# Performance work log

Measured on AMD Instinct MI355X. Metric: run time of the kernel, lower is better.

The kernel has to match this reference:

```python
"""One inference step of a hybrid autoregressive decoder (Hymba-style parallel head groups, DeepNorm post-LN).

Per layer (residual stream x, which in post-LN is already a LayerNorm output):
  p = x @ w_in, columns split into [q | k | v | a | g]
  group A (8 heads x 128): LongNet dilated causal sliding-window attention with no positional encoding.
    Every head attends under each (window, dilation) pattern (128,1), (512,4), (2048,16) to the keys
    at distances 0, d, 2d, ..., window behind it (gathered by stride); the three outputs are combined
    weighted by their softmax denominators.
  group B (1024 channels): Conformer convolution module: GLU(a, g) -> causal depthwise conv (width 31)
    -> LayerNorm over channels -> swish; its final pointwise projection is the B rows of w_out.
  z = [A | B] @ w_out ;  h = LN1(alpha*x + z) ;  y = LN2(alpha*h + relu(h @ w_up)^2 @ w_down)

Inputs:
  x_prompt (BATCH, SEQ, D_MODEL), x_sample (DEC_BATCH, DEC_SEQ, D_MODEL)
  cache_k, cache_v (DEPTH, DEC_BATCH, NB, 8, 128), NB = min(2048, PAST_LEN): K/V rows of the last NB positions
  state_conv (DEPTH, DEC_BATCH, 30, 1024): last 30 GLU outputs (depthwise-conv inputs)
Returns the tuple
  (y_prompt (BATCH, SEQ, D_MODEL),
   y_sample (DEC_BATCH, DEC_SEQ, D_MODEL),
   k_win_prompt, v_win_prompt (DEPTH, BATCH, min(2048, SEQ), 8, 128),
   conv_prompt (DEPTH, BATCH, 30, 1024),
   k_win_sample, v_win_sample (DEPTH, DEC_BATCH, NB, 8, 128)  [updated rolling window buffers],
   conv_sample (DEPTH, DEC_BATCH, 30, 1024))
"""
import jax, jax.numpy as jnp
from jax import lax

D_MODEL = 2048
BATCH = 4
SEQ = 2048
DEPTH = 1
DEC_BATCH = 8
DEC_SEQ = 8
PAST_LEN = 16384

N_HEADS_A = 8
HEAD_DIM = 128
D_ATTN = N_HEADS_A * HEAD_DIM
D_CONV = D_MODEL - D_ATTN
CONV_WIDTH = 31
DILATED_PATTERNS = ((128, 1), (512, 4), (2048, 16))
MAX_WINDOW = max(w for w, _ in DILATED_PATTERNS)
BAND_BLOCK = 128
D_FF = 4 * D_MODEL
D_IN = 3 * D_ATTN + 2 * D_CONV
LN_EPS = 1e-5
DN_ALPHA = (2 * DEPTH) ** 0.25
DN_BETA = (8 * DEPTH) ** -0.25
ATTN_SCALE = HEAD_DIM ** -0.5


def layer_norm(x, g, b):
    xf = x.astype(jnp.float32)
    mu = jnp.mean(xf, axis=-1, keepdims=True)
    var = jnp.mean(jnp.square(xf - mu), axis=-1, keepdims=True)
    y = (xf - mu) * lax.rsqrt(var + LN_EPS) * g.astype(jnp.float32) + b.astype(jnp.float32)
    return y.astype(x.dtype)


def split_proj(x, w_in):
    p = jnp.einsum('ntd,de->nte', x, w_in)
    q, k, v, a, g = jnp.split(p, [D_ATTN, 2 * D_ATTN, 3 * D_ATTN, 3 * D_ATTN + D_CONV], axis=-1)
    heads = lambda t: t.reshape(t.shape[0], t.shape[1], N_HEADS_A, HEAD_DIM)
    return heads(q), heads(k), heads(v), a * jax.nn.sigmoid(g)


def dilated_band_attention(q, k, v, dil, band):
    B, S, H, Dh = q.shape
    L = S // dil
    nb = -(-L // BAND_BLOCK)
    Lp = nb * BAND_BLOCK

    def residues(t):
        t = t.reshape(B, L, dil, H, Dh).transpose(0, 2, 1, 3, 4)
        t = jnp.pad(t, ((0, 0), (0, 0), (0, Lp - L), (0, 0), (0, 0)))
        return t.reshape(B, dil, nb, BAND_BLOCK, H, Dh)

    def with_prev(t):
        prev = jnp.pad(t[:, :, :-1], ((0, 0), (0, 0), (1, 0), (0, 0), (0, 0), (0, 0)))
        return jnp.concatenate([prev, t], axis=3)

    qb = residues(q).astype(jnp.float32)
    kk = with_prev(residues(k)).astype(jnp.float32)
    vv = with_prev(residues(v)).astype(jnp.float32)
    s = jnp.einsum('brnqhd,brnkhd->brnhqk', qb, kk) * ATTN_SCALE
    qi = jnp.arange(BAND_BLOCK)[:, None]
    ki = jnp.arange(2 * BAND_BLOCK)[None, :]
    delta = BAND_BLOCK + qi - ki
    kpos = jnp.arange(nb)[:, None, None] * BAND_BLOCK - BAND_BLOCK + ki[None]
    mask = (delta >= 0) & (delta <= band) & (kpos >= 0)
    s = jnp.where(mask[:, None], s, -jnp.inf)
    lse = jax.nn.logsumexp(s, axis=-1)
    p = jnp.exp(s - lse[..., None])
    o = jnp.einsum('brnhqk,brnkhd->brnqhd', p, vv)
    o = o.reshape(B, dil, Lp, H, Dh)[:, :, :L].transpose(0, 2, 1, 3, 4).reshape(B, S, H, Dh)
    lse = lse.transpose(0, 1, 2, 4, 3).reshape(B, dil, Lp, H)[:, :, :L]
    lse = lse.transpose(0, 2, 1, 3).reshape(B, S, H)
    return o, lse


def dilated_gather_attention(q, ext_k, ext_v, dil, band, n_buf):
    T = q.shape[1]
    j = jnp.arange(band + 1)
    idx = n_buf + jnp.arange(T)[:, None] - dil * j[None, :]
    valid = idx >= 0
    idx = jnp.maximum(idx, 0)
    kg = ext_k[:, idx].astype(jnp.float32)
    vg = ext_v[:, idx].astype(jnp.float32)
    s = jnp.einsum('nthd,ntjhd->nhtj', q.astype(jnp.float32), kg) * ATTN_SCALE
    s = jnp.where(valid[None, None], s, -jnp.inf)
    lse = jax.nn.logsumexp(s, axis=-1)
    p = jnp.exp(s - lse[..., None])
    o = jnp.einsum('nhtj,ntjhd->nthd', p, vg)
    return o, lse.transpose(0, 2, 1)


def combine_patterns(outs, lses):
    w = jax.nn.softmax(jnp.stack(lses), axis=0)
    return jnp.einsum('pnth,pnthd->nthd', w, jnp.stack(outs))


def conv_tail(u_ext, w_dw, b_dw, ln_g, ln_b):
    y = lax.conv_general_dilated(u_ext, w_dw[:, None, :], window_strides=(1,), padding='VALID',
                                 dimension_numbers=('NWC', 'WIO', 'NWC'),
                                 feature_group_count=D_CONV) + b_dw
    return jax.nn.silu(layer_norm(y, ln_g, ln_b))


def block_out(x, o_attn, c, w_out, ln1_g, ln1_b, w_up, w_down, ln2_g, ln2_b):
    n, t = x.shape[0], x.shape[1]
    mixed = jnp.concatenate([o_attn.astype(x.dtype).reshape(n, t, D_ATTN), c], axis=-1)
    z = jnp.einsum('nte,ed->ntd', mixed, w_out)
    h = layer_norm(DN_ALPHA * x + z, ln1_g, ln1_b)
    f = jnp.einsum('ntf,fd->ntd', jnp.square(jax.nn.relu(jnp.einsum('ntd,df->ntf', h, w_up))), w_down)
    return layer_norm(DN_ALPHA * h + f, ln2_g, ln2_b)


def setup_inputs(seed: int = 0) -> dict:
    key = jax.random.key(seed)
    ks = jax.random.split(key, 18)
    n_buf = min(MAX_WINDOW, PAST_LEN)
    nrm = lambda k, shape, scale: jax.random.normal(k, shape, jnp.float32) * scale
    return {
        'x_prompt': nrm(ks[0], (BATCH, SEQ, D_MODEL), 1.0),
        'x_sample': nrm(ks[1], (DEC_BATCH, DEC_SEQ, D_MODEL), 1.0),
        'cache_k': nrm(ks[2], (DEPTH, DEC_BATCH, n_buf, N_HEADS_A, HEAD_DIM), 1.0),
        'cache_v': nrm(ks[3], (DEPTH, DEC_BATCH, n_buf, N_HEADS_A, HEAD_DIM), 1.0),
        'state_conv': nrm(ks[4], (DEPTH, DEC_BATCH, CONV_WIDTH - 1, D_CONV), 0.5),
        'w_in': nrm(ks[5], (DEPTH, D_MODEL, D_IN), D_MODEL ** -0.5),
        'w_dw': nrm(ks[6], (DEPTH, CONV_WIDTH, D_CONV), CONV_WIDTH ** -0.5),
        'b_dw': nrm(ks[7], (DEPTH, D_CONV), 0.02),
        'ln_conv_g': 1.0 + nrm(ks[8], (DEPTH, D_CONV), 0.02),
        'ln_conv_b': nrm(ks[9], (DEPTH, D_CONV), 0.02),
        'w_out': nrm(ks[10], (DEPTH, D_ATTN + D_CONV, D_MODEL), (D_ATTN + D_CONV) ** -0.5 * DN_BETA),
        'ln1_g': 1.0 + nrm(ks[11], (DEPTH, D_MODEL), 0.02),
        'ln1_b': nrm(ks[12], (DEPTH, D_MODEL), 0.02),
        'w_up': nrm(ks[13], (DEPTH, D_MODEL, D_FF), D_MODEL ** -0.5),
        'w_down': nrm(ks[14], (DEPTH, D_FF, D_MODEL), D_FF ** -0.5 * DN_BETA),
        'ln2_g': 1.0 + nrm(ks[15], (DEPTH, D_MODEL), 0.02),
        'ln2_b': nrm(ks[16], (DEPTH, D_MODEL), 0.02),
    }


def reference(x_prompt, x_sample, cache_k, cache_v, state_conv, w_in, w_dw, b_dw, ln_conv_g,
              ln_conv_b, w_out, ln1_g, ln1_b, w_up, w_down, ln2_g, ln2_b):
    n_buf = cache_k.shape[2]
    keep_p = min(MAX_WINDOW, x_prompt.shape[1])
    xp, xs = x_prompt, x_sample
    kp_l, vp_l, cp_l, ks_l, vs_l, cs_l = [], [], [], [], [], []
    for l in range(DEPTH):
        q, k, v, u = split_proj(xp, w_in[l])
        outs, lses = zip(*[dilated_band_attention(q, k, v, d, w // d) for w, d in DILATED_PATTERNS])
        o = combine_patterns(outs, lses)
        u_ext = jnp.pad(u, ((0, 0), (CONV_WIDTH - 1, 0), (0, 0)))
        c = conv_tail(u_ext, w_dw[l], b_dw[l], ln_conv_g[l], ln_conv_b[l])
        kp_l.append(k[:, -keep_p:])
        vp_l.append(v[:, -keep_p:])
        cp_l.append(u_ext[:, -(CONV_WIDTH - 1):])
        xp = block_out(xp, o, c, w_out[l], ln1_g[l], ln1_b[l], w_up[l], w_down[l], ln2_g[l], ln2_b[l])
        q, k, v, u = split_proj(xs, w_in[l])
        ext_k = jnp.concatenate([cache_k[l], k], axis=1)
        ext_v = jnp.concatenate([cache_v[l], v], axis=1)
        outs, lses = zip(*[dilated_gather_attention(q, ext_k, ext_v, d, w // d, n_buf)
                           for w, d in DILATED_PATTERNS])
        o = combine_patterns(outs, lses)
        u_ext = jnp.concatenate([state_conv[l], u], axis=1)
        c = conv_tail(u_ext, w_dw[l], b_dw[l], ln_conv_g[l], ln_conv_b[l])
        ks_l.append(ext_k[:, -n_buf:])
        vs_l.append(ext_v[:, -n_buf:])
        cs_l.append(u_ext[:, -(CONV_WIDTH - 1):])
        xs = block_out(xs, o, c, w_out[l], ln1_g[l], ln1_b[l], w_up[l], w_down[l], ln2_g[l], ln2_b[l])
    return (xp, xs, jnp.stack(kp_l), jnp.stack(vp_l), jnp.stack(cp_l),
            jnp.stack(ks_l), jnp.stack(vs_l), jnp.stack(cs_l))
```

## Files before the change

kernel.hip:

```cpp
#include <hip/hip_runtime.h>
#include <hip/hip_cooperative_groups.h>
#include <cstdio>
#include <cstdint>
namespace cg = cooperative_groups;
namespace pg8 {
#define PG8_LAS __attribute__((address_space(3)))
typedef unsigned short bf16_t;
typedef short bf16x8 __attribute__((ext_vector_type(8)));
typedef float f32x4 __attribute__((ext_vector_type(4)));
typedef unsigned u32x4 __attribute__((ext_vector_type(4)));
constexpr int BM = 256, BK = 64, HALF = 128, HTB = HALF * BK * 2  , STAGE_BYTES = 8 * HTB, NXCD = 8, WGM = 8;

__host__ __device__ __forceinline__ int lds_byte(int r, int c) { const int st = (r >> 4) * 2 + (c >> 5), rr = r & 15, cc = c & 31, ob = rr * 64 + cc * 2; return st * 1024 + (ob ^ (((ob >> 9) & 1) << 5)); }
__host__ __device__ __forceinline__ void stage_rc(int b, int& R, int& C) { const int st = b / 1024, sb = b % 1024, swz = sb ^ (((sb >> 9) & 1) << 5); R = (st >> 1) * 16 + swz / 64; C = (st & 1) * 32 + (swz % 64) / 2; }
__host__ __device__ __forceinline__ int perm32(int rho) { const int n = rho >> 4, i = rho & 15; return 8 * (i >> 2) + 4 * n + (i & 3); }

struct Unit { int pm, pn; };
struct Gemm { const bf16_t* A; const bf16_t* Bt; int M, N, K; };

struct StaticOrder {
    int nM, nN, nwg, G, c;
    __host__ __device__ void init(int M, int N, int G_, int c_) { nM = M / BM; nN = N / BM; nwg = nM * nN; G = G_; c = c_; }
    __host__ __device__ bool next(int i, Unit& u) const {
        const long L = (long)i * G + c; if (L >= nwg) return false;
// ... 120 lines not shown
#undef PG8_LDB
#undef PG8_MMA
#undef PG8_WAIT_V
#undef PG8_WAIT_L
#undef PG8_BAR
#undef PG8_SCHED
}
}

#ifndef MK_N_LAUNCHES
#define MK_N_LAUNCHES 1
#endif
constexpr int N_PHASES = 11;
constexpr int DM = 2048, NBATCH = 4, SEQ = 2048, MP = NBATCH * SEQ, DB = 8, DS = 8, MS = DB * DS;
constexpr int NH = 8, HD = 128, DA = 1024, DC = 1024, DFF = 8192, DIN = 5120, NBUF = 2048;
constexpr float LN_EPS = 1e-5f;
constexpr float DN_ALPHA = 1.189207115002721f;
constexpr float SC2 = 0.08838834764831845f * 1.4426950408889634f;
constexpr float LOG2E = 1.4426950408889634f;

constexpr size_t O_YP = 0, O_YS = 16777216, O_KP = 16908288, O_VP = 25296896, O_CP = 33685504, O_KS = 33808384, O_VS = 50585600, O_CS = 67362816, O_END = 67608576;

constexpr size_t MiB = 1u << 20;
constexpr size_t WS_WIN = 2 * MiB, WS_WOUT = 22 * MiB, WS_WUP = 30 * MiB, WS_WDN = 62 * MiB;
constexpr size_t WS_T1 = 94 * MiB;
constexpr size_t WS_HB = 158 * MiB;
constexpr size_t WS_SMP = 190 * MiB;
constexpr size_t WS_XS = WS_SMP, WS_MIXS = WS_SMP + 256 * 1024, WS_HBS = WS_SMP + 512 * 1024, WS_T1S = WS_SMP + 1 * MiB, WS_PS = WS_SMP + 2 * MiB, WS_RS = WS_SMP + 4 * MiB;
constexpr size_t WS_XB = 196 * MiB;
constexpr size_t WS_QB = 228 * MiB, WS_KB = 244 * MiB, WS_VB = 260 * MiB;
constexpr size_t WS_U = 276 * MiB;
constexpr size_t WS_OP = 308 * MiB;
constexpr size_t WS_LSE = 356 * MiB;
constexpr size_t WS_R = 196 * MiB;
constexpr size_t WS_END = 357 * MiB;
static_assert(WS_VB - WS_KB == WS_KB - WS_QB, "q/k/v strides");

constexpr int LDS_BYTES = 147456;
constexpr int ATT_KOFF = 0, ATT_KSTR = 272, ATT_VOFF = 256 * 272, ATT_VSTR = 288;
static_assert(ATT_VOFF + 256 * ATT_VSTR <= LDS_BYTES, "attention LDS");

#define GAS __attribute__((address_space(1)))
#define LAS __attribute__((address_space(3)))
typedef unsigned short bf16;
typedef unsigned v4u __attribute__((ext_vector_type(4)));
typedef unsigned v2u __attribute__((ext_vector_type(2)));
typedef float f32x4 __attribute__((ext_vector_type(4)));
typedef float f32x2 __attribute__((ext_vector_type(2)));
typedef short bf16x8 __attribute__((ext_vector_type(8)));
typedef short s16x4 __attribute__((ext_vector_type(4)));
#define LDS_WAIT() asm volatile("s_waitcnt lgkmcnt(0)" ::: "memory")
using pg8::cvt_pk_bf16;

__device__ __forceinline__ float wave_sum(float v) {
#pragma unroll
    for (int o = 1; o < 64; o <<= 1) v += __shfl_xor(v, o);
    return v;
}
__device__ __forceinline__ float wave_max(float v) {
#pragma unroll
    for (int o = 1; o < 64; o <<= 1) v = fmaxf(v, __shfl_xor(v, o));
    return v;
}
__device__ __forceinline__ float fast_exp2(float x) { return __builtin_amdgcn_exp2f(x); }
__device__ __forceinline__ float sigmoidf_(float g) { return __builtin_amdgcn_rcpf(1.0f + fast_exp2(-g * LOG2E)); }
__device__ __forceinline__ float bf2f(unsigned short b) { return __uint_as_float(((unsigned)b) << 16); }

struct EpiG1 {
    static constexpr bool PERM = true, AFTER_DRAIN = false;
    bf16* QB; float* U; float* kout; float* convp;
    __device__ __forceinline__ void operator()(const f32x4 (&acc)[2][2][4][2], const pg8::Unit& u, int wr, int wc, int fr, int fq) const {
        const int row0 = u.pm * 256 + wr * 64 + fr;
        if (u.pn < 12) {
            const int t = u.pn >> 2; const int colt = (u.pn & 3) * 256 + wc * 32 + 8 * fq;
            bf16* B = QB + (size_t)t * ((WS_KB - WS_QB) / 2); float* O = kout + (size_t)(t == 2 ? 1 : 0) * (O_VP - O_KP);
#pragma unroll
            for (int ai = 0; ai < 2; ++ai)
#pragma unroll
                for (int m = 0; m < 4; ++m) { const size_t r = (size_t)(row0 + ai * 128 + m * 16);
#pragma unroll
                    for (int bj = 0; bj < 2; ++bj) { const f32x4 v0 = acc[ai][bj][m][0], v1 = acc[ai][bj][m][1]; const int c = colt + bj * 128;
                        v4u w; w.x = cvt_pk_bf16(v0[0], v0[1]); w.y = cvt_pk_bf16(v0[2], v0[3]); w.z = cvt_pk_bf16(v1[0], v1[1]); w.w = cvt_pk_bf16(v1[2], v1[3]);
                        *(v4u*)(B + r * 1024 + c) = w;
                        if (t != 0) { *(f32x4*)(O + r * 1024 + c) = v0; *(f32x4*)(O + r * 1024 + c + 4) = v1; } } }
        } else {
            const int j = u.pn - 12; const int colt = j * 128 + wc * 32 + 8 * fq;
#pragma unroll
            for (int ai = 0; ai < 2; ++ai)
#pragma unroll
                for (int m = 0; m < 4; ++m) { const int ri = row0 + ai * 128 + m * 16; const size_t r = (size_t)ri;
#pragma unroll
                    for (int n = 0; n < 2; ++n) { const f32x4 a = acc[ai][0][m][n], g = acc[ai][1][m][n]; f32x4 o;
#pragma unroll
                        for (int e = 0; e < 4; ++e) o[e] = a[e] * sigmoidf_(g[e]);
                        const int c = colt + 4 * n;
                        *(f32x4*)(U + r * 1024 + c) = o;
                        const int pos = ri & 2047;
                        if (pos >= 2018) *(f32x4*)(convp + ((size_t)((ri >> 11) * 30 + pos - 2018)) * 1024 + c) = o; } }
        }
    }
};
struct EpiRes {
    static constexpr bool PERM = false, AFTER_DRAIN = false;
    const float* base; float* out;
    __device__ __forceinline__ void operator()(const f32x4 (&acc)[2][2][4][2], const pg8::Unit& u, int wr, int wc, int fr, int fq) const {
        const int row0 = u.pm * 256 + wr * 64 + fr, col0 = u.pn * 256 + wc * 32 + 4 * fq;
#pragma unroll
        for (int ai = 0; ai < 2; ++ai)
#pragma unroll
            for (int m = 0; m < 4; ++m) { const size_t off = (size_t)(row0 + ai * 128 + m * 16) * DM + col0;
#pragma unroll
// ... 40 lines not shown
            for (int m = 0; m < 4; ++m) { const bf16x8 a = *(const bf16x8*)(ap + (size_t)(m * 16) * K + ks * 32);
                acc[m] = __builtin_amdgcn_mfma_f32_16x16x32_bf16(a, b, acc[m], 0, 0, 0); }
        }
#pragma unroll
        for (int m = 0; m < 4; ++m) red[(wave * 4 + m) * 64 + lane] = acc[m];
        __syncthreads();
        {
            const int row = tid >> 3, cp = tid & 7; const int m = row >> 4, q = (row & 15) >> 2, j = row & 3;
            float v0 = 0.f, v1 = 0.f;
            const LAS float* rf = (const LAS float*)lds;
#pragma unroll
            for (int w = 0; w < 8; ++w) { v0 += rf[(((w * 4 + m) * 64) + q * 16 + 2 * cp) * 4 + j]; v1 += rf[(((w * 4 + m) * 64) + q * 16 + 2 * cp + 1) * 4 + j]; }
            e(row, task * 16 + 2 * cp, v0, v1);
        }
        __syncthreads();
    }
}
struct SkStore { float* out; int ld; __device__ __forceinline__ void operator()(int r, int c, float v0, float v1) const { *(f32x2*)(out + (size_t)r * ld + c) = (f32x2){v0, v1}; } };
struct SkRes { const float* base; float* out; __device__ __forceinline__ void operator()(int r, int c, float v0, float v1) const { const f32x2 b = *(const f32x2*)(base + (size_t)r * DM + c); *(f32x2*)(out + (size_t)r * DM + c) = (f32x2){b.x * DN_ALPHA + v0, b.y * DN_ALPHA + v1}; } };
struct SkRelu2 { bf16* R; __device__ __forceinline__ void operator()(int r, int c, float v0, float v1) const { const float a = fmaxf(v0, 0.f), b = fmaxf(v1, 0.f); *(unsigned*)(R + (size_t)r * DFF + c) = cvt_pk_bf16(a * a, b * b); } };

__device__ __forceinline__ void transpose_item(const float* W, int K, int N, bf16* WT, int dst_n0, LAS float* scr, int k0, int n0, int lane) {
#pragma unroll 8
    for (int i = 0; i < 32; ++i) { const int kk = 2 * i + (lane >> 5); scr[kk * 33 + (lane & 31)] = W[(size_t)(k0 + kk) * N + n0 + (lane & 31)]; }
    LDS_WAIT(); asm volatile("" ::: "memory");
    const int c = lane & 7;
#pragma unroll
    for (int j = 0; j < 4; ++j) { const int n = (lane >> 3) + 8 * j; const LAS float* s = scr + (8 * c) * 33 + n;
        v4u o; o.x = cvt_pk_bf16(s[0 * 33], s[1 * 33]); o.y = cvt_pk_bf16(s[2 * 33], s[3 * 33]); o.z = cvt_pk_bf16(s[4 * 33], s[5 * 33]); o.w = cvt_pk_bf16(s[6 * 33], s[7 * 33]);
        *(v4u*)(WT + (size_t)(dst_n0 + n) * K + k0 + 8 * c) = o; }
    LDS_WAIT(); asm volatile("" ::: "memory");
}
__device__ __forceinline__ int win_dst(int n0) {
    if (n0 < 3072) return n0;
    if (n0 < 4096) { const int c = n0 - 3072; return 3072 + (c >> 7) * 256 + (c & 127); }
    const int c = n0 - 4096; return 3072 + (c >> 7) * 256 + 128 + (c & 127);
}

template <bool WB>
__device__ __forceinline__ void ln_row(const float* in, float* out, bf16* outb, const float* g, const float* b, int lane) {
    const f32x4* xr = (const f32x4*)in + lane; f32x4 v[8]; float s = 0.f;
#pragma unroll
    for (int j = 0; j < 8; ++j) { v[j] = xr[64 * j]; s += (v[j].x + v[j].y) + (v[j].z + v[j].w); }
    const float mean = wave_sum(s) * (1.f / DM); float s2 = 0.f;
#pragma unroll
    for (int j = 0; j < 8; ++j) { v[j] = v[j] - mean; s2 += (v[j].x * v[j].x + v[j].y * v[j].y) + (v[j].z * v[j].z + v[j].w * v[j].w); }
    const float rstd = 1.f / sqrtf(wave_sum(s2) * (1.f / DM) + LN_EPS);
#pragma unroll
    for (int j = 0; j < 8; ++j) { const f32x4 gg = ((const f32x4*)g)[64 * j + lane], bb = ((const f32x4*)b)[64 * j + lane];
        const f32x4 o = v[j] * rstd * gg + bb; ((f32x4*)out)[64 * j + lane] = o;
        if (WB) { v2u w; w.x = cvt_pk_bf16(o.x, o.y); w.y = cvt_pk_bf16(o.z, o.w); ((v2u*)outb)[64 * j + lane] = w; } }
}

template <int NTOK, class LD>
__device__ __forceinline__ void conv_core(const LD& ld, const float* w_dw, const float* b_dw, const float* lg, const float* lb, bf16* mix0, LAS float* red, int tid, int lane, int wave) {
    const int c = tid * 2;
    f32x2 w[31];
#pragma unroll
    for (int j = 0; j < 31; ++j) w[j] = *(const f32x2*)(w_dw + j * 1024 + c);
    const f32x2 bias = *(const f32x2*)(b_dw + c);
    f32x2 acc[NTOK];
#pragma unroll
    for (int tt = 0; tt < NTOK; ++tt) acc[tt] = bias;
#pragma unroll
    for (int i = 0; i < NTOK + 30; ++i) { if ((i & 7) == 0) asm volatile("" ::: "memory");
        const f32x2 u = ld(i, c);
#pragma unroll
        for (int tt = 0; tt < NTOK; ++tt) { const int j = i - tt; if (j >= 0 && j <= 30) acc[tt] += u * w[j]; } }
#pragma unroll
    for (int tt = 0; tt < NTOK; ++tt) { const float s1 = wave_sum(acc[tt].x + acc[tt].y), s2 = wave_sum(acc[tt].x * acc[tt].x + acc[tt].y * acc[tt].y);
        if (lane == 0) { red[(wave * NTOK + tt) * 2] = s1; red[(wave * NTOK + tt) * 2 + 1] = s2; } }
    __syncthreads();
    const f32x2 gg = *(const f32x2*)(lg + c), bb = *(const f32x2*)(lb + c);
#pragma unroll
    for (int tt = 0; tt < NTOK; ++tt) { float s1 = 0.f, s2 = 0.f;
#pragma unroll
        for (int ww = 0; ww < 8; ++ww) { s1 += red[(ww * NTOK + tt) * 2]; s2 += red[(ww * NTOK + tt) * 2 + 1]; }
        const float mean = s1 * (1.f / 1024.f), var = s2 * (1.f / 1024.f) - mean * mean, rstd = 1.f / sqrtf(fmaxf(var, 0.f) + LN_EPS);
        f32x2 y = (acc[tt] - mean) * rstd * gg + bb;
        y.x = y.x * sigmoidf_(y.x); y.y = y.y * sigmoidf_(y.y);
        *(unsigned*)(mix0 + (size_t)tt * DM + c) = cvt_pk_bf16(y.x, y.y); }
    __syncthreads();
}
struct LdPrompt { const float* U; int b, t0;
    __device__ __forceinline__ f32x2 operator()(int i, int c) const { const int pos = t0 - 30 + i; if (pos < 0) return (f32x2){0.f, 0.f}; return *(const f32x2*)(U + (size_t)(b * 2048 + pos) * 1024 + c); } };
struct LdSample { const float* state; const float* PS; float* convs; int n;
    __device__ __forceinline__ f32x2 operator()(int i, int c) const {
        if (i < 30) return *(const f32x2*)(state + (size_t)(n * 30 + i) * 1024 + c);
        const float* pr = PS + (size_t)(n * 8 + i - 30) * DIN + 3072 + (c >> 7) * 256 + (c & 127);
        const f32x2 a = *(const f32x2*)pr, g = *(const f32x2*)(pr + 128);
        const f32x2 u = (f32x2){a.x * sigmoidf_(g.x), a.y * sigmoidf_(g.y)};
        *(f32x2*)(convs + (size_t)(n * 30 + i - 8) * 1024 + c) = u;
        return u; } };

__device__ __forceinline__ void attn_item(LAS unsigned char* lds, const bf16* QB, const bf16* KB, const bf16* VB, bf16* OP, float* LSE, int it, int tid, int lane, int wave) {
    const int bh = it / 48, rem = it - bh * 48, p = rem >> 4, idx = rem & 15;
    const int b = bh >> 3, h = bh & 7, dil = 1 << (2 * p);
    const int cls = p == 0 ? 0 : (p == 1 ? (idx & 3) : idx), blk = p == 0 ? idx : (p == 1 ? (idx >> 2) : 0);
    const int kb0 = blk == 0 ? 8 : 0;
    const int fr = lane & 15, fq = lane >> 4;
    for (int c = tid; c < 4096; c += 512) { const int row = c >> 4, ch = c & 15;
        if (row >= kb0 * 16) { const size_t tok = (size_t)(b * 2048 + (blk * 128 - 128 + row) * dil + cls);
            const v4u kv = *(const v4u*)(KB + tok * 1024 + h * 128 + ch * 8), vv = *(const v4u*)(VB + tok * 1024 + h * 128 + ch * 8);
            *(LAS v4u*)(lds + ATT_KOFF + row * ATT_KSTR + ch * 16) = kv; *(LAS v4u*)(lds + ATT_VOFF + row * ATT_VSTR + ch * 16) = vv; } }
    const int qi = wave * 16 + fr;
    const size_t tq = (size_t)(b * 2048 + (blk * 128 + qi) * dil + cls);
    bf16x8 qf[4];
#pragma unroll
    for (int ks = 0; ks < 4; ++ks) qf[ks] = *(const bf16x8*)(QB + tq * 1024 + h * 128 + ks * 32 + fq * 8);
    __syncthreads();
    f32x4 S[9];
#pragma unroll
    for (int kk = 0; kk < 9; ++kk) { const int kb = wave + kk; f32x4 a = (f32x4){0.f, 0.f, 0.f, 0.f};
#pragma unroll
        for (int ks = 0; ks < 4; ++ks) { const bf16x8 kf = *(const LAS bf16x8*)(lds + ATT_KOFF + (kb * 16 + fr) * ATT_KSTR + (ks * 32 + fq * 8) * 2);
            a = __builtin_amdgcn_mfma_f32_16x16x32_bf16(kf, qf[ks], a, 0, 0, 0); }
        S[kk] = a; }
    float mx = -INFINITY;
#pragma unroll
    for (int kk = 0; kk < 9; ++kk) { const int kb = wave + kk;
#pragma unroll
        for (int j = 0; j < 4; ++j) { const int kidx = kb * 16 + fq * 4 + j; const bool valid = (kidx >= qi) && (kidx <= qi + 128) && (kb >= kb0);
            const float s = valid ? S[kk][j] * SC2 : -INFINITY; S[kk][j] = s; mx = fmaxf(mx, s); } }
    mx = fmaxf(mx, __shfl_xor(mx, 16)); mx = fmaxf(mx, __shfl_xor(mx, 32));
    float l = 0.f;
#pragma unroll
    for (int kk = 0; kk < 9; ++kk)
#pragma unroll
        for (int j = 0; j < 4; ++j) { const float e = fast_exp2(S[kk][j] - mx); S[kk][j] = e; l += e; }
    l += __shfl_xor(l, 16); l += __shfl_xor(l, 32);
    bf16x8 pf[5];
#pragma unroll
    for (int s = 0; s < 5; ++s) { v4u w; w.x = cvt_pk_bf16(S[2 * s][0], S[2 * s][1]); w.y = cvt_pk_bf16(S[2 * s][2], S[2 * s][3]);
        if (s < 4) { w.z = cvt_pk_bf16(S[2 * s + 1][0], S[2 * s + 1][1]); w.w = cvt_pk_bf16(S[2 * s + 1][2], S[2 * s + 1][3]); } else { w.z = 0u; w.w = 0u; }
        pf[s] = __builtin_bit_cast(bf16x8, w); }
    const float rl = 1.0f / l;
    bf16* orow = OP + (size_t)p * ((size_t)MP * 1024) + tq * 1024 + h * 128;
#pragma unroll
    for (int db = 0; db < 8; ++db) { f32x4 o = (f32x4){0.f, 0.f, 0.f, 0.f};
#pragma unroll
        for (int s = 0; s < 5; ++s) { int kbA = wave + 2 * s, kbB = wave + 2 * s + 1; kbA = kbA < kb0 ? kb0 : kbA; kbB = kbB < kb0 ? kb0 : (kbB > 15 ? 15 : kbB);
            const s16x4 r1 = __builtin_bit_cast(s16x4, __builtin_amdgcn_ds_read_tr16_b64_v4i16((LAS s16x4*)(lds + ATT_VOFF + (kbA * 16 + fq * 4 + (fr >> 2)) * ATT_VSTR + (db * 16 + 4 * (fr & 3)) * 2)));
            const s16x4 r2 = __builtin_bit_cast(s16x4, __builtin_amdgcn_ds_read_tr16_b64_v4i16((LAS s16x4*)(lds + ATT_VOFF + (kbB * 16 + fq * 4 + (fr >> 2)) * ATT_VSTR + (db * 16 + 4 * (fr & 3)) * 2)));
            const bf16x8 vf = (bf16x8){r1[0], r1[1], r1[2], r1[3], r2[0], r2[1], r2[2], r2[3]};
            o = __builtin_amdgcn_mfma_f32_16x16x32_bf16(vf, pf[s], o, 0, 0, 0); }
        v2u w; w.x = cvt_pk_bf16(o[0] * rl, o[1] * rl); w.y = cvt_pk_bf16(o[2] * rl, o[3] * rl);
        *(v2u*)(orow + db * 16 + fq * 4) = w; }
    if (fq == 0) LSE[(size_t)p * (MP * 8) + tq * 8 + h] = mx + __builtin_amdgcn_logf(l);
    __syncthreads();
}

__device__ __forceinline__ void sattn_item(LAS float* sc, const float* PS, const float* ck, const float* cv, bf16* MIXS, float* kws, float* vws, int n, int t, int h, int lane) {
    const float* prow = PS + (size_t)(n * 8 + t) * DIN;
    const int grp = lane >> 4, sub = lane & 15;
    const f32x4 q0 = *(const f32x4*)(prow + h * 128 + sub * 8), q1 = *(const f32x4*)(prow + h * 128 + sub * 8 + 4);
#pragma unroll 4
    for (int it = 0; it < 97; ++it) { const int kk = it * 4 + grp, kc = kk > 386 ? 386 : kk; const int p = kc >= 258 ? 2 : (kc >= 129 ? 1 : 0), j = kc - 129 * p; const int e = 2048 + t - (j << (2 * p));
        const float* kr = (e < 2048) ? ck + ((size_t)(n * 2048 + e) * 8 + h) * 128 : PS + (size_t)(n * 8 + e - 2048) * DIN + 1024 + h * 128;
        const f32x4 k0 = *(const f32x4*)(kr + sub * 8), k1 = *(const f32x4*)(kr + sub * 8 + 4);
        float d = (q0.x * k0.x + q0.y * k0.y) + (q0.z * k0.z + q0.w * k0.w) + (q1.x * k1.x + q1.y * k1.y) + (q1.z * k1.z + q1.w * k1.w);
        d += __shfl_xor(d, 1); d += __shfl_xor(d, 2); d += __shfl_xor(d, 4); d += __shfl_xor(d, 8);
        if (sub == 0 && kk < 387) sc[kk] = d * SC2; }
    LDS_WAIT(); asm volatile("" ::: "memory");
    float v[7]; float m = -INFINITY;
#pragma unroll
    for (int i = 0; i < 7; ++i) { const int kk = lane + 64 * i; v[i] = kk < 387 ? sc[kk] : -INFINITY; m = fmaxf(m, v[i]); }
    m = wave_max(m); float l = 0.f;
#pragma unroll
    for (int i = 0; i < 7; ++i) { const int kk = lane + 64 * i; const float e = fast_exp2(v[i] - m); l += e; if (kk < 387) sc[kk] = e; }
    l = wave_sum(l);
    LDS_WAIT(); asm volatile("" ::: "memory");
    f32x2 o = (f32x2){0.f, 0.f}; const int d2 = lane * 2;
#pragma unroll
    for (int p = 0; p < 3; ++p) {
#pragma unroll 8
        for (int j = 0; j < 129; ++j) { const int e = 2048 + t - (j << (2 * p));
            const float* vr = (e < 2048) ? cv + ((size_t)(n * 2048 + e) * 8 + h) * 128 : PS + (size_t)(n * 8 + e - 2048) * DIN + 2048 + h * 128;
            const float pw = sc[p * 129 + j]; const f32x2 vv = *(const f32x2*)(vr + d2); o += vv * pw; } }
    const float rl = 1.0f / l;
    *(unsigned*)(MIXS + (size_t)(n * 8 + t) * DM + h * 128 + d2) = cvt_pk_bf16(o.x * rl, o.y * rl);
    const size_t orow = ((size_t)(n * 2048 + 2040 + t) * 8 + h) * 128 + d2;
    *(f32x2*)(kws + orow) = *(const f32x2*)(prow + 1024 + h * 128 + d2);
    *(f32x2*)(vws + orow) = *(const f32x2*)(prow + 2048 + h * 128 + d2);
    LDS_WAIT(); asm volatile("" ::: "memory");
}

#define XB_TMO      128
#define XB_XCNT(j)  (256  + 64 * (j))
#define XB_XSUB(j)  (1280 + 64 * (j))
#define XB_XGEN(j)  (2304 + 64 * (j))
#define XB_TOP      3328
#define XB_TOPGEN   3392
#define XCD_BAR_WORDS 3456
#define XB_SPIN_CAP (1u << 18)

__device__ __forceinline__ unsigned xb_ld(unsigned* p)              { return __hip_atomic_load(p, __ATOMIC_RELAXED, __HIP_MEMORY_SCOPE_AGENT); }
__device__ __forceinline__ unsigned xb_add(unsigned* p, unsigned v) { return __hip_atomic_fetch_add(p, v, __ATOMIC_RELAXED, __HIP_MEMORY_SCOPE_AGENT); }
__device__ __forceinline__ unsigned xb_xcc_id() { return (unsigned)__builtin_amdgcn_s_getreg((3 << 11) | 20) & 0xFu; }
#define XB_SPIN(cond, bar) do { unsigned _sp = 0; while (cond) { __builtin_amdgcn_s_sleep(1); \
    if ((++_sp & 255u) == 0u) { if (xb_ld(&(bar)[XB_TMO])) break; if (_sp > XB_SPIN_CAP) { atomicAdd(&(bar)[XB_TMO], 1u); break; } } } } while (0)

struct XcdBarrier {
    unsigned* bar; unsigned x;
    volatile LAS unsigned* st;
};

__device__ __forceinline__ XcdBarrier xcd_barrier_post(unsigned* bar, volatile LAS unsigned* st) {
    XcdBarrier b; b.bar = bar; b.x = xb_xcc_id(); b.st = st;
    if (threadIdx.x == 0) (void)xb_add(&bar[XB_XCNT(b.x)], 1u);
    return b;
}
__device__ __forceinline__ void xcd_barrier_complete(unsigned* bar, unsigned x, unsigned& nloc, unsigned& nx) {
    const unsigned G = gridDim.x * gridDim.y * gridDim.z;
    unsigned sum, cnt, mine, sp = 0u;
    for (;;) {
        sum = 0u; cnt = 0u; mine = 0u;
#pragma unroll
        for (unsigned j = 0; j < 16; ++j) { const unsigned c = xb_ld(&bar[XB_XCNT(j)]); sum += c; cnt += (c > 0u) ? 1u : 0u; mine = (j == x) ? c : mine; }
        if (sum == G) break;
        __builtin_amdgcn_s_sleep(1);
        if ((++sp & 255u) == 0u) { if (xb_ld(&bar[XB_TMO])) break; if (sp > XB_SPIN_CAP) { atomicAdd(&bar[XB_TMO], 1u); break; } }
    }
    nloc = mine > 0u ? mine : 1u; nx = cnt > 0u ? cnt : 1u;
}

__device__ __forceinline__ void xcd_barrier(const XcdBarrier& b) {
    asm volatile("s_waitcnt vmcnt(0)" ::: "memory");
    __syncthreads();
    if (threadIdx.x == 0) {
        unsigned* bar = b.bar;
        __builtin_amdgcn_s_waitcnt(0);
        unsigned nloc = b.st[0], nx = b.st[1];
        if (nloc == 0u) { xcd_barrier_complete(bar, b.x, nloc, nx); b.st[0] = nloc; b.st[1] = nx; }
        const unsigned old = xb_add(&bar[XB_XSUB(b.x)], 1u);
        const unsigned gen = old / nloc;
        if (old + 1u == (gen + 1u) * nloc) {
            __builtin_amdgcn_fence(__ATOMIC_RELEASE, "agent");
// ... 38 lines not shown
#endif
#define REPS(k) _Pragma("nounroll") for (int rep_ = 0; rep_ < 1 + ((REP_MASK >> (k)) & 1); ++rep_)
#ifndef PH_MASK
#define PH_MASK 0x7FF
#endif
#define IN(k) (((PH_MASK >> (k)) & 1) && lo <= (k) && (k) < hi)
#define SEAM(k) do { if (IN(k) && IN((k) + 1)) xcd_barrier(bar); } while (0)
    unsigned char* ws = args.ws; float* out = args.out;
    const float* x_prompt = args.in[0]; const float* x_sample = args.in[1]; const float* cache_k = args.in[2]; const float* cache_v = args.in[3]; const float* state_conv = args.in[4];
    const float* w_in = args.in[5]; const float* w_dw = args.in[6]; const float* b_dw = args.in[7]; const float* lncg = args.in[8]; const float* lncb = args.in[9];
    const float* w_out = args.in[10]; const float* ln1g = args.in[11]; const float* ln1b = args.in[12]; const float* w_up = args.in[13]; const float* w_down = args.in[14];
    const float* ln2g = args.in[15]; const float* ln2b = args.in[16];
    bf16* WIN = (bf16*)(ws + WS_WIN); bf16* WOUT = (bf16*)(ws + WS_WOUT); bf16* WUP = (bf16*)(ws + WS_WUP); bf16* WDN = (bf16*)(ws + WS_WDN);
    float* T1 = (float*)(ws + WS_T1); bf16* HB = (bf16*)(ws + WS_HB);
    bf16* XS = (bf16*)(ws + WS_XS); bf16* MIXS = (bf16*)(ws + WS_MIXS); bf16* HBS = (bf16*)(ws + WS_HBS); float* T1S = (float*)(ws + WS_T1S); float* PS = (float*)(ws + WS_PS); bf16* RS = (bf16*)(ws + WS_RS);
    bf16* XB = (bf16*)(ws + WS_XB); bf16* MIXED = (bf16*)(ws + WS_XB); bf16* QB = (bf16*)(ws + WS_QB); bf16* KB = (bf16*)(ws + WS_KB); bf16* VB = (bf16*)(ws + WS_VB);
    float* U = (float*)(ws + WS_U); bf16* OP = (bf16*)(ws + WS_OP); float* LSE = (float*)(ws + WS_LSE); bf16* R = (bf16*)(ws + WS_R);

    if (IN(0)) {
        LAS float* scr = (LAS float*)(lds + wave * 8448);
        constexpr int I_IN = 32 * 160, I_OUT = 32 * 64, I_UP = 32 * 256, I_DN = 128 * 64;
        for (int it = gw; it < I_IN + I_OUT + I_UP + I_DN; it += NGW) {
            int r = it;
            if (r < I_IN) { const int kb = r / 160, nb = r % 160; transpose_item(w_in, DM, DIN, WIN, win_dst(32 * nb), scr, 64 * kb, 32 * nb, lane); continue; } r -= I_IN;
            if (r < I_OUT) { const int kb = r / 64, nb = r % 64; transpose_item(w_out, DM, DM, WOUT, 32 * nb, scr, 64 * kb, 32 * nb, lane); continue; } r -= I_OUT;
            if (r < I_UP) { const int kb = r / 256, nb = r % 256; transpose_item(w_up, DM, DFF, WUP, 32 * nb, scr, 64 * kb, 32 * nb, lane); continue; } r -= I_UP;
            { const int kb = r / 64, nb = r % 64; transpose_item(w_down, DFF, DM, WDN, 32 * nb, scr, 64 * kb, 32 * nb, lane); }
        }
        for (int i = gtid; i < MP * DM / 8; i += NT) { const f32x4 a = ((const f32x4*)x_prompt)[2 * i], b = ((const f32x4*)x_prompt)[2 * i + 1];
            v4u o; o.x = cvt_pk_bf16(a.x, a.y); o.y = cvt_pk_bf16(a.z, a.w); o.z = cvt_pk_bf16(b.x, b.y); o.w = cvt_pk_bf16(b.z, b.w); ((v4u*)XB)[i] = o; }
        for (int i = gtid; i < MS * DM / 8; i += NT) { const f32x4 a = ((const f32x4*)x_sample)[2 * i], b = ((const f32x4*)x_sample)[2 * i + 1];
            v4u o; o.x = cvt_pk_bf16(a.x, a.y); o.y = cvt_pk_bf16(a.z, a.w); o.z = cvt_pk_bf16(b.x, b.y); o.w = cvt_pk_bf16(b.z, b.w); ((v4u*)XS)[i] = o; }
        {
            const f32x4* sk = (const f32x4*)cache_k; const f32x4* sv = (const f32x4*)cache_v; f32x4* dk = (f32x4*)(out + O_KS); f32x4* dv = (f32x4*)(out + O_VS);
            for (int i = gtid; i < 8 * 522240; i += NT) { const int n = i / 522240, r = i - n * 522240; const size_t d = (size_t)n * 524288 + r;
                dk[d] = sk[d + 2048]; dv[d] = sv[d + 2048]; }
            const f32x4* ss = (const f32x4*)state_conv; f32x4* dc = (f32x4*)(out + O_CS);
            for (int i = gtid; i < 8 * 5632; i += NT) { const int n = i / 5632, r = i - n * 5632; dc[(size_t)n * 7680 + r] = ss[(size_t)n * 7680 + 2048 + r]; }
        }
    }
    SEAM(0);
    for (int es_ = 0; es_ < EXTRA_SYNCS; ++es_) xcd_barrier(bar);
    if (IN(1)) {
        pg8::Gemm g{XB, WIN, MP, DIN, DM}; pg8::StaticOrder S; S.init(MP, DIN, G, bx);
        EpiG1 E{QB, U, out + O_KP, out + O_CP};
        pg8::gemm_phase<EpiG1, pg8::StaticOrder, true, true>(lds, g, S, E);
        skinny_phase(lds, XS, WIN, DIN, DM, (G == 256) ? (bx >= 128 ? bx - 128 : (1 << 30)) : vb, (G == 256) ? 128 : G, SkStore{PS, DIN});
    }
    SEAM(1);
    if (IN(2)) {
        for (int it = bx; it < 1536; it += G) attn_item(lds, QB, KB, VB, OP, LSE, it, tid, lane, wave);
    }
    if (IN(3)) {
        for (int it = bx; it < 1032; it += G) {
            if (it < 1024) { const int b = it >> 8, t0 = (it & 255) * 8;
                conv_core<8>(LdPrompt{U, b, t0}, w_dw, b_dw, lncg, lncb, MIXED + (size_t)(b * 2048 + t0) * DM + 1024, (LAS float*)lds, tid, lane, wave); }
            else { const int n = it - 1024;
                conv_core<8>(LdSample{state_conv, PS, out + O_CS, n}, w_dw, b_dw, lncg, lncb, MIXS + (size_t)(n * 8) * DM + 1024, (LAS float*)lds, tid, lane, wave); }
        }
    }
    if (IN(4)) {
        for (int it = G - 1 - bx; it < 64; it += G) sattn_item((LAS float*)(lds + 4096 + wave * 1600), PS, cache_k, cache_v, MIXS, out + O_KS, out + O_VS, it >> 3, it & 7, wave, lane);
    }
    SEAM(4);
    if (IN(5)) {
        for (int i = gtid; i < MP * 128; i += NT) { const int tok = i >> 7, h = (i >> 4) & 7, ch = i & 15;
            const float l0 = LSE[(size_t)tok * 8 + h], l1 = LSE[(size_t)MP * 8 + (size_t)tok * 8 + h], l2 = LSE[(size_t)2 * MP * 8 + (size_t)tok * 8 + h];
            const float m = fmaxf(l0, fmaxf(l1, l2)); float w0 = fast_exp2(l0 - m), w1 = fast_exp2(l1 - m), w2 = fast_exp2(l2 - m); const float inv = 1.0f / (w0 + w1 + w2); w0 *= inv; w1 *= inv; w2 *= inv;
            const size_t off = (size_t)tok * 1024 + h * 128 + ch * 8;
            const v4u a0 = *(const v4u*)(OP + off), a1 = *(const v4u*)(OP + (size_t)MP * 1024 + off), a2 = *(const v4u*)(OP + (size_t)2 * MP * 1024 + off);
            v4u o;
#pragma unroll
            for (int e = 0; e < 4; ++e) { const float lo_ = w0 * __uint_as_float(a0[e] << 16) + w1 * __uint_as_float(a1[e] << 16) + w2 * __uint_as_float(a2[e] << 16);
                const float hi_ = w0 * __uint_as_float(a0[e] & 0xffff0000u) + w1 * __uint_as_float(a1[e] & 0xffff0000u) + w2 * __uint_as_float(a2[e] & 0xffff0000u);
                o[e] = cvt_pk_bf16(lo_, hi_); }
            *(v4u*)(MIXED + (size_t)tok * DM + h * 128 + ch * 8) = o; }
    }
    SEAM(5);
    if (IN(6)) {
        pg8::Gemm g{MIXED, WOUT, MP, DM, DM}; pg8::StaticOrder S; S.init(MP, DM, G, bx);
        EpiRes E{x_prompt, T1};
        pg8::gemm_phase<EpiRes, pg8::StaticOrder, true, true>(lds, g, S, E);
        skinny_phase(lds, MIXS, WOUT, DM, DM, vb, G, SkRes{x_sample, T1S});
    }
    SEAM(6);
    if (IN(7)) {
        for (int r = gw; r < MP + MS; r += NGW) {
            if (r < MP) ln_row<true>(T1 + (size_t)r * DM, T1 + (size_t)r * DM, HB + (size_t)r * DM, ln1g, ln1b, lane);
            else { const int rs = r - MP; ln_row<true>(T1S + (size_t)rs * DM, T1S + (size_t)rs * DM, HBS + (size_t)rs * DM, ln1g, ln1b, lane); }
        }
    }
    SEAM(7);
    if (IN(8)) {
        pg8::Gemm g{HB, WUP, MP, DFF, DM}; pg8::StaticOrder S; S.init(MP, DFF, G, bx);
        EpiRelu2 E{R};
        pg8::gemm_phase<EpiRelu2, pg8::StaticOrder, true, true>(lds, g, S, E);
        skinny_phase(lds, HBS, WUP, DFF, DM, vb, G, SkRelu2{RS});
    }
    SEAM(8);
    if (IN(9)) {
        pg8::Gemm g{R, WDN, MP, DM, DFF}; pg8::StaticOrder S; S.init(MP, DM, G, bx);
        EpiRes E{T1, out + O_YP};
        pg8::gemm_phase<EpiRes, pg8::StaticOrder, true, true>(lds, g, S, E);
        skinny_phase(lds, RS, WDN, DM, DFF, vb, G, SkRes{T1S, out + O_YS});
    }
    SEAM(9);
    if (IN(10)) {
        for (int r = gw; r < MP + MS; r += NGW) { float* yr = out + (size_t)r * DM;
            ln_row<false>(yr, yr, nullptr, ln2g, ln2b, lane); }
    }
#undef IN
#undef SEAM
}

extern "C" void kernel_launch(void* const* d_in, const int* in_sizes, int n_in, void* d_out, int out_size, void* d_ws, size_t ws_size, hipStream_t stream) {
// ... 27 lines not shown
```

Measured before the change: 1.186 ms.

## Rework conv chunking, split decode attention per pattern, DPP reductions, batched KV loads

The wave reduction moves from shuffle-xor to DPP row operations plus readlane. The conv module now handles 32 tokens per item with a sliding register window over 4 chunks, so each input row is loaded once instead of being reloaded by overlapping 8-token items. Decode attention is split so each wave handles one (head, pattern) pair. The three partial results are merged through LDS, giving 256 blocks instead of 64 one-wave items. Prompt attention batches its K/V global loads into registers before writing to LDS to expose memory-level parallelism, at the cost of higher register pressure.

```diff
diff --git a/kernel.hip b/kernel.hip
--- a/kernel.hip
+++ b/kernel.hip
@@ -196,11 +196,11 @@
 #define LDS_WAIT() asm volatile("s_waitcnt lgkmcnt(0)" ::: "memory")
 using pg8::cvt_pk_bf16;
 
-__device__ __forceinline__ float wave_sum(float v) {
-#pragma unroll
-    for (int o = 1; o < 64; o <<= 1) v += __shfl_xor(v, o);
-    return v;
-}
+template <int CTRL> __device__ __forceinline__ float dpp_add(float v) { return v + __int_as_float(__builtin_amdgcn_update_dpp(0, __float_as_int(v), CTRL, 0xF, 0xF, true)); }
+__device__ __forceinline__ float sum8(float v) { v = dpp_add<0xB1>(v); v = dpp_add<0x4E>(v); v = dpp_add<0x141>(v); return v; }
+__device__ __forceinline__ float row16_sum(float v) { return dpp_add<0x140>(sum8(v)); }
+__device__ __forceinline__ float rdlane(float v, int l) { return __int_as_float(__builtin_amdgcn_readlane(__float_as_int(v), l)); }
+__device__ __forceinline__ float wave_sum(float v) { v = row16_sum(v); return (rdlane(v, 0) + rdlane(v, 16)) + (rdlane(v, 32) + rdlane(v, 48)); }
 __device__ __forceinline__ float wave_max(float v) {
 #pragma unroll
     for (int o = 1; o < 64; o <<= 1) v = fmaxf(v, __shfl_xor(v, o));
@@ -347,34 +347,42 @@
         if (WB) { v2u w; w.x = cvt_pk_bf16(o.x, o.y); w.y = cvt_pk_bf16(o.z, o.w); ((v2u*)outb)[64 * j + lane] = w; } }
 }
 
-template <int NTOK, class LD>
-__device__ __forceinline__ void conv_core(const LD& ld, const float* w_dw, const float* b_dw, const float* lg, const float* lb, bf16* mix0, LAS float* red, int tid, int lane, int wave) {
+template <class LD>
+__device__ __forceinline__ void conv_item(const LD& ld, int nch, const float* w_dw, const float* b_dw, const float* lg, const float* lb, bf16* mix0, LAS float* red, int tid, int lane, int wave) {
     const int c = tid * 2;
     f32x2 w[31];
 #pragma unroll
     for (int j = 0; j < 31; ++j) w[j] = *(const f32x2*)(w_dw + j * 1024 + c);
-    const f32x2 bias = *(const f32x2*)(b_dw + c);
-    f32x2 acc[NTOK];
-#pragma unroll
-    for (int tt = 0; tt < NTOK; ++tt) acc[tt] = bias;
-#pragma unroll
-    for (int i = 0; i < NTOK + 30; ++i) { if ((i & 7) == 0) asm volatile("" ::: "memory");
-        const f32x2 u = ld(i, c);
-#pragma unroll
-        for (int tt = 0; tt < NTOK; ++tt) { const int j = i - tt; if (j >= 0 && j <= 30) acc[tt] += u * w[j]; } }
-#pragma unroll
-    for (int tt = 0; tt < NTOK; ++tt) { const float s1 = wave_sum(acc[tt].x + acc[tt].y), s2 = wave_sum(acc[tt].x * acc[tt].x + acc[tt].y * acc[tt].y);
-        if (lane == 0) { red[(wave * NTOK + tt) * 2] = s1; red[(wave * NTOK + tt) * 2 + 1] = s2; } }
-    __syncthreads();
-    const f32x2 gg = *(const f32x2*)(lg + c), bb = *(const f32x2*)(lb + c);
-#pragma unroll
-    for (int tt = 0; tt < NTOK; ++tt) { float s1 = 0.f, s2 = 0.f;
-#pragma unroll
-        for (int ww = 0; ww < 8; ++ww) { s1 += red[(ww * NTOK + tt) * 2]; s2 += red[(ww * NTOK + tt) * 2 + 1]; }
-        const float mean = s1 * (1.f / 1024.f), var = s2 * (1.f / 1024.f) - mean * mean, rstd = 1.f / sqrtf(fmaxf(var, 0.f) + LN_EPS);
-        f32x2 y = (acc[tt] - mean) * rstd * gg + bb;
-        y.x = y.x * sigmoidf_(y.x); y.y = y.y * sigmoidf_(y.y);
-        *(unsigned*)(mix0 + (size_t)tt * DM + c) = cvt_pk_bf16(y.x, y.y); }
+    const f32x2 bias = *(const f32x2*)(b_dw + c), gg = *(const f32x2*)(lg + c), bb = *(const f32x2*)(lb + c);
+    f32x2 win[38];
+#pragma unroll
+    for (int i = 0; i < 30; ++i) win[i] = ld(i, c);
+#pragma nounroll
+    for (int ch = 0; ch < nch; ++ch) {
+#pragma unroll
+        for (int k = 0; k < 8; ++k) win[30 + k] = ld(30 + 8 * ch + k, c);
+        f32x2 acc[8];
+#pragma unroll
+        for (int tt = 0; tt < 8; ++tt) { f32x2 a = bias;
+#pragma unroll
+            for (int j = 0; j < 31; ++j) a += win[tt + j] * w[j];
+            acc[tt] = a; }
+        LAS float* rb = red + (ch & 1) * 128;
+#pragma unroll
+        for (int tt = 0; tt < 8; ++tt) { const float s1 = wave_sum(acc[tt].x + acc[tt].y), s2 = wave_sum(acc[tt].x * acc[tt].x + acc[tt].y * acc[tt].y);
+            if (lane == 0) *(LAS f32x2*)(rb + (tt * 8 + wave) * 2) = (f32x2){s1, s2}; }
+        __syncthreads();
+        const f32x2 pr = *(const LAS f32x2*)(rb + lane * 2);
+        const float t1 = sum8(pr.x), t2 = sum8(pr.y);
+#pragma unroll
+        for (int tt = 0; tt < 8; ++tt) { const float s1 = rdlane(t1, tt * 8), s2 = rdlane(t2, tt * 8);
+            const float mean = s1 * (1.f / 1024.f), var = s2 * (1.f / 1024.f) - mean * mean, rstd = 1.f / sqrtf(fmaxf(var, 0.f) + LN_EPS);
+            f32x2 y = (acc[tt] - mean) * rstd * gg + bb;
+            y.x = y.x * sigmoidf_(y.x); y.y = y.y * sigmoidf_(y.y);
+            *(unsigned*)(mix0 + (size_t)(ch * 8 + tt) * DM + c) = cvt_pk_bf16(y.x, y.y); }
+#pragma unroll
+        for (int i = 0; i < 30; ++i) win[i] = win[i + 8];
+    }
     __syncthreads();
 }
 struct LdPrompt { const float* U; int b, t0;
@@ -394,10 +402,15 @@
     const int cls = p == 0 ? 0 : (p == 1 ? (idx & 3) : idx), blk = p == 0 ? idx : (p == 1 ? (idx >> 2) : 0);
     const int kb0 = blk == 0 ? 8 : 0;
     const int fr = lane & 15, fq = lane >> 4;
-    for (int c = tid; c < 4096; c += 512) { const int row = c >> 4, ch = c & 15;
-        if (row >= kb0 * 16) { const size_t tok = (size_t)(b * 2048 + (blk * 128 - 128 + row) * dil + cls);
-            const v4u kv = *(const v4u*)(KB + tok * 1024 + h * 128 + ch * 8), vv = *(const v4u*)(VB + tok * 1024 + h * 128 + ch * 8);
-            *(LAS v4u*)(lds + ATT_KOFF + row * ATT_KSTR + ch * 16) = kv; *(LAS v4u*)(lds + ATT_VOFF + row * ATT_VSTR + ch * 16) = vv; } }
+    {
+        v4u kr[8], vr[8]; const int row0 = tid >> 4, ch = tid & 15;
+#pragma unroll
+        for (int i = 0; i < 8; ++i) if (i >= (kb0 >> 1)) { const int row = row0 + 32 * i; const size_t tok = (size_t)(b * 2048 + (blk * 128 - 128 + row) * dil + cls);
+            kr[i] = *(const v4u*)(KB + tok * 1024 + h * 128 + ch * 8); vr[i] = *(const v4u*)(VB + tok * 1024 + h * 128 + ch * 8); }
+#pragma unroll
+        for (int i = 0; i < 8; ++i) if (i >= (kb0 >> 1)) { const int row = row0 + 32 * i;
+            *(LAS v4u*)(lds + ATT_KOFF + row * ATT_KSTR + ch * 16) = kr[i]; *(LAS v4u*)(lds + ATT_VOFF + row * ATT_VSTR + ch * 16) = vr[i]; }
+    }
     const int qi = wave * 16 + fr;
     const size_t tq = (size_t)(b * 2048 + (blk * 128 + qi) * dil + cls);
     bf16x8 qf[4];
@@ -445,39 +458,54 @@
     __syncthreads();
 }
 
-__device__ __forceinline__ void sattn_item(LAS float* sc, const float* PS, const float* ck, const float* cv, bf16* MIXS, float* kws, float* vws, int n, int t, int h, int lane) {
+__device__ __forceinline__ void sattn_block(LAS float* sm, const float* PS, const float* ck, const float* cv, bf16* MIXS, float* kws, float* vws, int bi, int tid, int lane, int wave) {
+    const int n = bi >> 5, t = (bi >> 2) & 7, hp = bi & 3;
     const float* prow = PS + (size_t)(n * 8 + t) * DIN;
-    const int grp = lane >> 4, sub = lane & 15;
-    const f32x4 q0 = *(const f32x4*)(prow + h * 128 + sub * 8), q1 = *(const f32x4*)(prow + h * 128 + sub * 8 + 4);
-#pragma unroll 4
-    for (int it = 0; it < 97; ++it) { const int kk = it * 4 + grp, kc = kk > 386 ? 386 : kk; const int p = kc >= 258 ? 2 : (kc >= 129 ? 1 : 0), j = kc - 129 * p; const int e = 2048 + t - (j << (2 * p));
-        const float* kr = (e < 2048) ? ck + ((size_t)(n * 2048 + e) * 8 + h) * 128 : PS + (size_t)(n * 8 + e - 2048) * DIN + 1024 + h * 128;
-        const f32x4 k0 = *(const f32x4*)(kr + sub * 8), k1 = *(const f32x4*)(kr + sub * 8 + 4);
-        float d = (q0.x * k0.x + q0.y * k0.y) + (q0.z * k0.z + q0.w * k0.w) + (q1.x * k1.x + q1.y * k1.y) + (q1.z * k1.z + q1.w * k1.w);
-        d += __shfl_xor(d, 1); d += __shfl_xor(d, 2); d += __shfl_xor(d, 4); d += __shfl_xor(d, 8);
-        if (sub == 0 && kk < 387) sc[kk] = d * SC2; }
-    LDS_WAIT(); asm volatile("" ::: "memory");
-    float v[7]; float m = -INFINITY;
-#pragma unroll
-    for (int i = 0; i < 7; ++i) { const int kk = lane + 64 * i; v[i] = kk < 387 ? sc[kk] : -INFINITY; m = fmaxf(m, v[i]); }
-    m = wave_max(m); float l = 0.f;
-#pragma unroll
-    for (int i = 0; i < 7; ++i) { const int kk = lane + 64 * i; const float e = fast_exp2(v[i] - m); l += e; if (kk < 387) sc[kk] = e; }
-    l = wave_sum(l);
-    LDS_WAIT(); asm volatile("" ::: "memory");
-    f32x2 o = (f32x2){0.f, 0.f}; const int d2 = lane * 2;
-#pragma unroll
-    for (int p = 0; p < 3; ++p) {
-#pragma unroll 8
-        for (int j = 0; j < 129; ++j) { const int e = 2048 + t - (j << (2 * p));
-            const float* vr = (e < 2048) ? cv + ((size_t)(n * 2048 + e) * 8 + h) * 128 : PS + (size_t)(n * 8 + e - 2048) * DIN + 2048 + h * 128;
-            const float pw = sc[p * 129 + j]; const f32x2 vv = *(const f32x2*)(vr + d2); o += vv * pw; } }
-    const float rl = 1.0f / l;
-    *(unsigned*)(MIXS + (size_t)(n * 8 + t) * DM + h * 128 + d2) = cvt_pk_bf16(o.x * rl, o.y * rl);
-    const size_t orow = ((size_t)(n * 2048 + 2040 + t) * 8 + h) * 128 + d2;
-    *(f32x2*)(kws + orow) = *(const f32x2*)(prow + 1024 + h * 128 + d2);
-    *(f32x2*)(vws + orow) = *(const f32x2*)(prow + 2048 + h * 128 + d2);
-    LDS_WAIT(); asm volatile("" ::: "memory");
+    if (wave < 6) {
+        const int h = hp * 2 + (wave >= 3 ? 1 : 0), p = wave >= 3 ? wave - 3 : wave;
+        const int grp = lane >> 4, sub = lane & 15;
+        const f32x4 q0 = *(const f32x4*)(prow + h * 128 + sub * 8), q1 = *(const f32x4*)(prow + h * 128 + sub * 8 + 4);
+        LAS float* ssc = sm + 8 * 136 + wave * 132;
+        float m = -INFINITY;
+#pragma nounroll
+        for (int bt = 0; bt < 3; ++bt) { f32x4 k0[11], k1[11];
+#pragma unroll
+            for (int i = 0; i < 11; ++i) { const int j = (bt * 11 + i) * 4 + grp, jc = j > 128 ? 128 : j; const int e = 2048 + t - (jc << (2 * p));
+                const float* kr = (e < 2048) ? ck + ((size_t)(n * 2048 + e) * 8 + h) * 128 : PS + (size_t)(n * 8 + e - 2048) * DIN + 1024 + h * 128;
+                k0[i] = *(const f32x4*)(kr + sub * 8); k1[i] = *(const f32x4*)(kr + sub * 8 + 4); }
+#pragma unroll
+            for (int i = 0; i < 11; ++i) { const int j = (bt * 11 + i) * 4 + grp;
+                float d = (q0.x * k0[i].x + q0.y * k0[i].y) + (q0.z * k0[i].z + q0.w * k0[i].w) + (q1.x * k1[i].x + q1.y * k1[i].y) + (q1.z * k1[i].z + q1.w * k1[i].w);
+                d = row16_sum(d); const float sv = j <= 128 ? d * SC2 : -INFINITY; m = fmaxf(m, sv);
+                if (sub == 0) ssc[(bt * 11 + i) * 4 + grp] = sv; } }
+        m = fmaxf(m, __shfl_xor(m, 16)); m = fmaxf(m, __shfl_xor(m, 32));
+        LDS_WAIT(); asm volatile("" ::: "memory");
+        float l = 0.f; f32x4 o0 = (f32x4){0.f, 0.f, 0.f, 0.f}, o1 = o0;
+#pragma nounroll
+        for (int bt = 0; bt < 3; ++bt) { f32x4 v0[11], v1[11];
+#pragma unroll
+            for (int i = 0; i < 11; ++i) { const int j = (bt * 11 + i) * 4 + grp, jc = j > 128 ? 128 : j; const int e = 2048 + t - (jc << (2 * p));
+                const float* vr = (e < 2048) ? cv + ((size_t)(n * 2048 + e) * 8 + h) * 128 : PS + (size_t)(n * 8 + e - 2048) * DIN + 2048 + h * 128;
+                v0[i] = *(const f32x4*)(vr + sub * 8); v1[i] = *(const f32x4*)(vr + sub * 8 + 4); }
+#pragma unroll
+            for (int i = 0; i < 11; ++i) { const float pw = fast_exp2(ssc[(bt * 11 + i) * 4 + grp] - m); l += pw; o0 += v0[i] * pw; o1 += v1[i] * pw; } }
+        l += __shfl_xor(l, 16); l += __shfl_xor(l, 32);
+#pragma unroll
+        for (int e = 0; e < 4; ++e) { o0[e] += __shfl_xor(o0[e], 16); o0[e] += __shfl_xor(o0[e], 32); o1[e] += __shfl_xor(o1[e], 16); o1[e] += __shfl_xor(o1[e], 32); }
+        LAS float* w = sm + wave * 136;
+        if (lane == 0) { w[0] = m; w[1] = l; }
+        if (grp == 0) { *(LAS f32x4*)(w + 8 + sub * 8) = o0; *(LAS f32x4*)(w + 8 + sub * 8 + 4) = o1; }
+    }
+    __syncthreads();
+    if (tid < 256) { const int ii = tid >> 7, d = tid & 127, h = hp * 2 + ii; const LAS float* w = sm + ii * 3 * 136;
+        const float m0 = w[0], m1 = w[136], m2 = w[272], M = fmaxf(m0, fmaxf(m1, m2));
+        const float e0 = fast_exp2(m0 - M), e1 = fast_exp2(m1 - M), e2 = fast_exp2(m2 - M);
+        const float L = w[1] * e0 + w[137] * e1 + w[273] * e2;
+        const float o = (w[8 + d] * e0 + w[136 + 8 + d] * e1 + w[272 + 8 + d] * e2) / L;
+        MIXS[(size_t)(n * 8 + t) * DM + h * 128 + d] = (bf16)(cvt_pk_bf16(o, 0.f) & 0xffffu);
+        const size_t orow = ((size_t)(n * 2048 + 2040 + t) * 8 + h) * 128 + d;
+        kws[orow] = prow[1024 + h * 128 + d]; vws[orow] = prow[2048 + h * 128 + d]; }
+    __syncthreads();
 }
 
 #define XB_TMO      128
@@ -622,15 +650,15 @@
         for (int it = bx; it < 1536; it += G) attn_item(lds, QB, KB, VB, OP, LSE, it, tid, lane, wave);
     }
     if (IN(3)) {
-        for (int it = bx; it < 1032; it += G) {
-            if (it < 1024) { const int b = it >> 8, t0 = (it & 255) * 8;
-                conv_core<8>(LdPrompt{U, b, t0}, w_dw, b_dw, lncg, lncb, MIXED + (size_t)(b * 2048 + t0) * DM + 1024, (LAS float*)lds, tid, lane, wave); }
-            else { const int n = it - 1024;
-                conv_core<8>(LdSample{state_conv, PS, out + O_CS, n}, w_dw, b_dw, lncg, lncb, MIXS + (size_t)(n * 8) * DM + 1024, (LAS float*)lds, tid, lane, wave); }
+        for (int it = bx; it < 264; it += G) {
+            if (it < 256) { const int b = it >> 6, t0 = (it & 63) * 32;
+                conv_item(LdPrompt{U, b, t0}, 4, w_dw, b_dw, lncg, lncb, MIXED + (size_t)(b * 2048 + t0) * DM + 1024, (LAS float*)lds, tid, lane, wave); }
+            else { const int n = it - 256;
+                conv_item(LdSample{state_conv, PS, out + O_CS, n}, 1, w_dw, b_dw, lncg, lncb, MIXS + (size_t)(n * 8) * DM + 1024, (LAS float*)lds, tid, lane, wave); }
         }
     }
     if (IN(4)) {
-        for (int it = G - 1 - bx; it < 64; it += G) sattn_item((LAS float*)(lds + 4096 + wave * 1600), PS, cache_k, cache_v, MIXS, out + O_KS, out + O_VS, it >> 3, it & 7, wave, lane);
+        for (int it = G - 1 - bx; it < 256; it += G) sattn_block((LAS float*)(lds + 4096), PS, cache_k, cache_v, MIXS, out + O_KS, out + O_VS, it, tid, lane, wave);
     }
     SEAM(4);
     if (IN(5)) {
```

New measurement: 1.074 ms. 9.4% less time.
